# Kernel optimization log

Measured on AMD Instinct MI355X. Metric: run time of the kernel, lower is better.

The kernel has to match this reference:

```python
import math
import jax, jax.numpy as jnp
from jax import lax

D_MODEL = 1024
BATCH = 8
SEQ = 4096
DEPTH = 4

GRID_W = 64
CTX_LEN = 256
N_MIXERS = 3
D_FF = 4 * D_MODEL
NORM_EPS = 1e-6
N_MOD = 6
S5_GROUP = 16
S5_GROUPS = D_MODEL // S5_GROUP
S5_STATE = 64
S5_DT_MIN = 1e-3
S5_DT_MAX = 1e-1
DIFF_HEAD_DIM = 64
DIFF_HEADS = D_MODEL // (2 * DIFF_HEAD_DIM)
DIFF_V_DIM = 2 * DIFF_HEAD_DIM
ROPE_BASE = 10000.0
Q_BLOCK = 128
FOURIER_GROUPS = 4
FOURIER_CH = D_MODEL // FOURIER_GROUPS
N_S5_LAYERS = (DEPTH + 2) // 3
N_DIFF_LAYERS = (DEPTH + 1) // 3
N_FOURIER_LAYERS = DEPTH // 3


def _rmsnorm(x, g):
    x32 = x.astype(jnp.float32)
    y = x32 * lax.rsqrt(jnp.mean(x32 * x32, axis=-1, keepdims=True) + NORM_EPS)
    return (y * g.astype(jnp.float32)).astype(x.dtype)


def _modulate(h, shift, scale):
    return h * (1 + scale) + shift


def _sqrelu_mlp(h, w1, w2):
    a = jax.nn.relu(h @ w1)
    return (a * a) @ w2


def _s5_discretize(lam_re, lam_im, log_dt, b_re, b_im):
    f32 = jnp.float32
    lam_re = lam_re.astype(f32)
    lam_im = lam_im.astype(f32)
    dt = jnp.exp(log_dt.astype(f32))[:, None]
    mag = jnp.exp(lam_re * dt)
    a_re = mag * jnp.cos(lam_im * dt)
    a_im = mag * jnp.sin(lam_im * dt)
    n_re = a_re - 1.0
    n_im = a_im
    den = lam_re * lam_re + lam_im * lam_im
    k_re = (n_re * lam_re + n_im * lam_im) / den
    k_im = (n_im * lam_re - n_re * lam_im) / den
    b_re = b_re.astype(f32)
    b_im = b_im.astype(f32)
    bb_re = k_re[..., None] * b_re - k_im[..., None] * b_im
    bb_im = k_re[..., None] * b_im + k_im[..., None] * b_re
    return a_re, a_im, bb_re, bb_im


def _complex_combine(e1, e2):
    a1r, a1i, b1r, b1i = e1
    a2r, a2i, b2r, b2i = e2
    return (a2r * a1r - a2i * a1i,
            a2r * a1i + a2i * a1r,
            a2r * b1r - a2i * b1i + b2r,
            a2r * b1i + a2i * b1r + b2i)


def _s5_states(u, a_re, a_im, bb_re, bb_im, h0, reverse):
    bu_re = jnp.einsum('blgh,gph->blgp', u, bb_re)
    bu_im = jnp.einsum('blgh,gph->blgp', u, bb_im)
    if reverse:
        bu_re = jnp.flip(bu_re, 1)
        bu_im = jnp.flip(bu_im, 1)
    shape = (1, u.shape[1]) + a_re.shape
    ar = jnp.broadcast_to(a_re, shape)
    ai = jnp.broadcast_to(a_im, shape)
    acr, aci, hr, hi = lax.associative_scan(_complex_combine, (ar, ai, bu_re, bu_im), axis=1)
    if h0 is not None:
        h0r = h0[0][:, None]
        h0i = h0[1][:, None]
        hr = hr + acr * h0r - aci * h0i
        hi = hi + acr * h0i + aci * h0r
    final = (hr[:, -1], hi[:, -1])
    if reverse:
        hr = jnp.flip(hr, 1)
        hi = jnp.flip(hi, 1)
    return hr, hi, final


def _s5_readout(s_re, s_im, c_re, c_im):
    return jnp.einsum('blgp,ghp->blgh', s_re, c_re) - jnp.einsum('blgp,ghp->blgh', s_im, c_im)


def _s5_output(y, u, d, w_glu, dtype):
    bsz, n = y.shape[:2]
    z = jax.nn.gelu(y.reshape(bsz, n, D_MODEL) + d.astype(jnp.float32) * u.reshape(bsz, n, D_MODEL))
    g = z.astype(dtype) @ w_glu
    return g[..., :D_MODEL] * jax.nn.sigmoid(g[..., D_MODEL:])


def _s5_mixer(h_lat, h_ctx, lam_re, lam_im, log_dt, b_re, b_im, c_re, c_im, d, w_glu, ctx_out):
    f32 = jnp.float32
    bsz, n_lat, _ = h_lat.shape
    n_ctx = h_ctx.shape[1]
    u_lat = h_lat.astype(f32).reshape(bsz, n_lat, S5_GROUPS, S5_GROUP)
    u_ctx = h_ctx.astype(f32).reshape(bsz, n_ctx, S5_GROUPS, S5_GROUP)
    ys_lat = []
    ys_ctx = []
    for direction in range(2):
        reverse = direction == 1
        a_re, a_im, bb_re, bb_im = _s5_discretize(lam_re[direction], lam_im[direction], log_dt[direction], b_re[direction], b_im[direction])
        cr = c_re[direction].astype(f32)
        ci = c_im[direction].astype(f32)
        s_re, s_im, final = _s5_states(u_ctx, a_re, a_im, bb_re, bb_im, None, reverse)
        if ctx_out:
            ys_ctx.append(_s5_readout(s_re, s_im, cr, ci))
        s_re, s_im, _ = _s5_states(u_lat, a_re, a_im, bb_re, bb_im, final, reverse)
        ys_lat.append(_s5_readout(s_re, s_im, cr, ci))
    out_lat = _s5_output(ys_lat[0] + ys_lat[1], u_lat, d, w_glu, h_lat.dtype)
    out_ctx = _s5_output(ys_ctx[0] + ys_ctx[1], u_ctx, d, w_glu, h_ctx.dtype) if ctx_out else None
    return out_lat, out_ctx


def _axial_rope_tables(n_tokens):
    f32 = jnp.float32
    rows = n_tokens // GRID_W
    row = jnp.repeat(jnp.arange(rows, dtype=f32), GRID_W)
    col = jnp.tile(jnp.arange(GRID_W, dtype=f32), rows)
    half = DIFF_HEAD_DIM // 2
    inv = jnp.power(ROPE_BASE, -jnp.arange(0, half, 2, dtype=f32) / half)
    ang_r = row[:, None] * inv
    ang_c = col[:, None] * inv
    ex = lambda a: a[:, None, None, :]
    return (ex(jnp.cos(ang_r)), ex(jnp.sin(ang_r)), ex(jnp.cos(ang_c)), ex(jnp.sin(ang_c)))


def _rot_half(xh, cos, sin):
    x1, x2 = jnp.split(xh, 2, axis=-1)
    return jnp.concatenate([x1 * cos - x2 * sin, x1 * sin + x2 * cos], axis=-1)


def _axial_rope(x, rope):
    cr, sr, cc, sc = rope
    half = DIFF_HEAD_DIM // 2
    xf = x.astype(jnp.float32)
    out = jnp.concatenate([_rot_half(xf[..., :half], cr, sr), _rot_half(xf[..., half:], cc, sc)], axis=-1)
    return out.astype(x.dtype)


def _diff_qkv(h, w_qkv, q_norm, k_norm):
    bsz, n, _ = h.shape
    q, k, v = jnp.split(h @ w_qkv, 3, axis=-1)
    q = _rmsnorm(q.reshape(bsz, n, DIFF_HEADS, 2, DIFF_HEAD_DIM), q_norm)
    k = _rmsnorm(k.reshape(bsz, n, DIFF_HEADS, 2, DIFF_HEAD_DIM), k_norm)
    v = v.reshape(bsz, n, DIFF_HEADS, DIFF_V_DIM)
    return q, k, v


def _diff_attend(q, k, v, lam):
    s = jnp.einsum('bqhcd,bkhcd->bhcqk', q, k, preferred_element_type=jnp.float32) * (DIFF_HEAD_DIM ** -0.5)
    p = jax.nn.softmax(s, axis=-1)
    w = p[:, :, 0] - lam * p[:, :, 1]
    return jnp.einsum('bhqk,bkhe->bqhe', w.astype(v.dtype), v)


def _diff_mixer(h_lat, h_ctx, rope, w_qkv, q_norm, k_norm, lam_params, subln, w_o, lam_init, ctx_out):
    bsz, n_lat, _ = h_lat.shape
    q_l, k_l, v_l = _diff_qkv(h_lat, w_qkv, q_norm, k_norm)
    q_c, k_c, v_c = _diff_qkv(h_ctx, w_qkv, q_norm, k_norm)
    q_l = _axial_rope(q_l, rope)
    k_l = _axial_rope(k_l, rope)
    lp = lam_params.astype(jnp.float32)
    lam = jnp.exp(jnp.sum(lp[0] * lp[1])) - jnp.exp(jnp.sum(lp[2] * lp[3])) + lam_init
    k_all = jnp.concatenate([k_l, k_c], axis=1)
    v_all = jnp.concatenate([v_l, v_c], axis=1)
    n_blocks = n_lat // Q_BLOCK
    qb = q_l.reshape(bsz, n_blocks, Q_BLOCK, DIFF_HEADS, 2, DIFF_HEAD_DIM).transpose(1, 0, 2, 3, 4, 5)
    o = lax.map(lambda qq: _diff_attend(qq, k_all, v_all, lam), qb)
    o_l = o.transpose(1, 0, 2, 3, 4).reshape(bsz, n_lat, DIFF_HEADS, DIFF_V_DIM)

    def finish(oo):
        oo = _rmsnorm(oo, subln) * (1.0 - lam_init)
        return oo.reshape(oo.shape[0], oo.shape[1], D_MODEL) @ w_o

    out_l = finish(o_l)
    out_c = finish(_diff_attend(q_c, k_c, v_c, lam)) if ctx_out else None
    return out_l, out_c


def _fourier_mixer(h, w_f, b_f):
    bsz, n, _ = h.shape
    hg = h.astype(jnp.float32).reshape(bsz, n, FOURIER_GROUPS, FOURIER_CH)
    f = jnp.fft.fft2(hg, axes=(1, 3), norm='ortho').real
    return f.reshape(bsz, n, D_MODEL).astype(h.dtype) @ w_f + b_f


def setup_inputs(seed: int = 0) -> dict:
    key = jax.random.key(seed)
    ks = jax.random.split(key, 32)
    f32 = jnp.float32
    D = D_MODEL
    G, P, H = S5_GROUPS, S5_STATE, S5_GROUP
    nA, nB, nC = N_S5_LAYERS, N_DIFF_LAYERS, N_FOURIER_LAYERS

    def nrm(k, shape, std):
        return std * jax.random.normal(k, shape, f32)

    n_idx = jnp.arange(P, dtype=f32)
    return {
        'x': nrm(ks[0], (BATCH, SEQ, D), 1.0),
        'c': nrm(ks[1], (BATCH, D), 1.0),
        'ctx': nrm(ks[2], (BATCH, CTX_LEN, D), 1.0),
        'c_ctx': nrm(ks[3], (D,), 1.0),
        'w_mod': nrm(ks[4], (DEPTH, D, N_MOD * D), 0.5 * D ** -0.5),
        'b_mod': nrm(ks[5], (DEPTH, N_MOD * D), 0.02),
        'norm_g': 1.0 + nrm(ks[6], (DEPTH, 2, D), 0.02),
        'mlp_w1': nrm(ks[7], (DEPTH, D, D_FF), D ** -0.5),
        'mlp_w2': nrm(ks[8], (DEPTH, D_FF, D), D_FF ** -0.5),
        's5_lambda_re': -0.5 + nrm(ks[9], (nA, 2, G, P), 0.01),
        's5_lambda_im': math.pi * n_idx + nrm(ks[10], (nA, 2, G, P), 0.01),
        's5_log_dt': jax.random.uniform(ks[11], (nA, 2, G), f32, math.log(S5_DT_MIN), math.log(S5_DT_MAX)),
        's5_b_re': nrm(ks[12], (nA, 2, G, P, H), (2.0 * H) ** -0.5),
        's5_b_im': nrm(ks[13], (nA, 2, G, P, H), (2.0 * H) ** -0.5),
        's5_c_re': nrm(ks[14], (nA, 2, G, H, P), (2.0 * P) ** -0.5),
        's5_c_im': nrm(ks[15], (nA, 2, G, H, P), (2.0 * P) ** -0.5),
        's5_d': nrm(ks[16], (nA, D), 1.0),
        's5_w_glu': nrm(ks[17], (nA, D, 2 * D), D ** -0.5),
        'diff_w_qkv': nrm(ks[18], (nB, D, 3 * D), D ** -0.5),
        'diff_q_norm': 1.0 + nrm(ks[19], (nB, DIFF_HEAD_DIM), 0.02),
        'diff_k_norm': 1.0 + nrm(ks[20], (nB, DIFF_HEAD_DIM), 0.02),
        'diff_lambda': nrm(ks[21], (nB, 4, DIFF_HEAD_DIM), 0.1),
        'diff_subln': 1.0 + nrm(ks[22], (nB, DIFF_V_DIM), 0.02),
        'diff_w_o': nrm(ks[23], (nB, D, D), D ** -0.5),
        'fourier_w': nrm(ks[24], (nC, D, D), D ** -0.5),
        'fourier_b': nrm(ks[25], (nC, D), 0.02),
    }


def reference(x, c, ctx, c_ctx, w_mod, b_mod, norm_g, mlp_w1, mlp_w2,
              s5_lambda_re, s5_lambda_im, s5_log_dt, s5_b_re, s5_b_im, s5_c_re, s5_c_im,
              s5_d, s5_w_glu, diff_w_qkv, diff_q_norm, diff_k_norm, diff_lambda, diff_subln,
              diff_w_o, fourier_w, fourier_b):
    n_lat = x.shape[1]
    rope = _axial_rope_tables(n_lat)
    cond_lat = jax.nn.silu(c)
    cond_ctx = jax.nn.silu(c_ctx)
    for i in range(DEPTH):
        last = i == DEPTH - 1
        mod_l = (cond_lat @ w_mod[i] + b_mod[i]).reshape(-1, N_MOD, 1, D_MODEL)
        mod_c = (cond_ctx @ w_mod[i] + b_mod[i]).reshape(N_MOD, D_MODEL)
        h_l = _modulate(_rmsnorm(x, norm_g[i, 0]), mod_l[:, 0], mod_l[:, 1])
        h_c = _modulate(_rmsnorm(ctx, norm_g[i, 0]), mod_c[0], mod_c[1])
        kind = i % N_MIXERS
        j = i // N_MIXERS
        if kind == 0:
            o_l, o_c = _s5_mixer(h_l, h_c, s5_lambda_re[j], s5_lambda_im[j], s5_log_dt[j],
                                 s5_b_re[j], s5_b_im[j], s5_c_re[j], s5_c_im[j], s5_d[j],
                                 s5_w_glu[j], not last)
        elif kind == 1:
            lam_init = 0.8 - 0.6 * math.exp(-0.3 * i)
            o_l, o_c = _diff_mixer(h_l, h_c, rope, diff_w_qkv[j], diff_q_norm[j], diff_k_norm[j],
                                   diff_lambda[j], diff_subln[j], diff_w_o[j], lam_init, not last)
# ... rest of the reference not shown
```

## Files before the change

kernel.hip:

```cpp
#include <hip/hip_runtime.h>
#include <hip/hip_cooperative_groups.h>
#include <cstdio>
#include <cstdint>
namespace cg = cooperative_groups;

#define LAS __attribute__((address_space(3)))
typedef unsigned short bf16_t;
typedef short bf16x8 __attribute__((ext_vector_type(8)));
typedef float f32x2 __attribute__((ext_vector_type(2)));
typedef float f32x4 __attribute__((ext_vector_type(4)));
typedef float f32x16 __attribute__((ext_vector_type(16)));
typedef unsigned u32x2 __attribute__((ext_vector_type(2)));
typedef unsigned u32x4 __attribute__((ext_vector_type(4)));
typedef __bf16 bf16x2_t __attribute__((ext_vector_type(2)));

__device__ __forceinline__ unsigned pk2(float lo, float hi) { f32x2 v = {lo, hi}; bf16x2_t b = __builtin_convertvector(v, bf16x2_t); return __builtin_bit_cast(unsigned, b); }
__device__ __forceinline__ float bflo(unsigned w) { return __uint_as_float(w << 16); }
__device__ __forceinline__ float bfhi(unsigned w) { return __uint_as_float(w & 0xffff0000u); }
__device__ __forceinline__ float shx(float v, int lane, int m) { return __int_as_float(__builtin_amdgcn_ds_bpermute((lane ^ m) << 2, __float_as_int(v))); }
__device__ __forceinline__ float wave_sum(float v, int lane) {
#pragma unroll
    for (int o = 1; o < 64; o <<= 1) v += shx(v, lane, o);
    return v;
}
__device__ __forceinline__ float xhalf_max(float v) { auto rr = __builtin_amdgcn_permlane32_swap(__float_as_uint(v), __float_as_uint(v), false, false); return fmaxf(__uint_as_float(rr[0]), __uint_as_float(rr[1])); }
__device__ __forceinline__ float xhalf_sum(float v) { auto rr = __builtin_amdgcn_permlane32_swap(__float_as_uint(v), __float_as_uint(v), false, false); return __uint_as_float(rr[0]) + __uint_as_float(rr[1]); }
__device__ __forceinline__ int fresh_tid(int wave0) { int l; asm volatile("v_mbcnt_lo_u32_b32 %0, -1, 0\n\tv_mbcnt_hi_u32_b32 %0, -1, %0" : "=v"(l)); return wave0 * 64 + l; }
#define LAUNDER_V(x) asm volatile("" : "+v"(x))
__device__ __forceinline__ float max3f(float a, float b, float c) { float r; asm("v_max3_f32 %0, %1, %2, %3" : "=v"(r) : "v"(a), "v"(b), "v"(c)); return r; }
__device__ __forceinline__ float sigmoidf_(float x) { return 1.0f / (1.0f + __expf(-x)); }
__device__ __forceinline__ float gelu_tanh(float x) { const float u = 0.7978845608028654f * (x + 0.044715f * x * x * x); return x * sigmoidf_(2.0f * u); }

constexpr int D = 1024, TL = 32768, TC = 2048, TA = TL + TC, DFF = 4096, NMOD = 6;
constexpr int NCH = 1088;
constexpr int UGP = 768;
constexpr float EPS = 1e-6f;
constexpr float LAM_INIT = 0.35550906759f;
constexpr float QSCALE = 0.125f * 1.4426950408889634f;
#ifndef REP_MASK
#define REP_MASK 0
#endif
#define NREP(bit) ((REP_MASK >> (bit)) & 1 ? 2 : 1)
#ifndef ATT_THR
#define ATT_THR 16.0f
#endif

constexpr size_t MiB = 1u << 20;
constexpr size_t WS_W1T = 0, WS_W2T = 32 * MiB, WS_GLUT = 64 * MiB, WS_QKVT = 72 * MiB, WS_WOT = 78 * MiB, WS_FWT = 80 * MiB;
constexpr size_t WS_ZERO = 474 * MiB, WS_CTL = 475 * MiB, CTL_BYTES = 16384;
constexpr size_t WS_PART = 476 * MiB;
constexpr int KSPLIT = 8;
constexpr size_t WS_MOD = 82 * MiB, WS_KTAB = 83 * MiB, WS_XCTX = 91 * MiB, WS_HN = 99 * MiB, WS_H = 202 * MiB, WS_END = 474 * MiB;
constexpr size_t WS_SLOC = WS_H, WS_W1S = WS_H + 68 * MiB, WS_W3S = WS_H + 84 * MiB, WS_Z = WS_H + 132 * MiB;
constexpr size_t WS_QK = WS_H, WS_VT = WS_H + 136 * MiB;
constexpr size_t WS_PQT = WS_H, WS_PQC = WS_H + 128 * MiB, WS_B2 = WS_H + 136 * MiB, WS_CS = WS_H + 264 * MiB, WS_CN256 = WS_H + 265 * MiB, WS_W1M = WS_H + 266 * MiB, WS_W2M = WS_H + 267 * MiB;

constexpr int LDS_BYTES = 147456;

struct Params {
    const float *x, *c, *ctx, *c_ctx, *w_mod, *b_mod, *norm_g, *mlp_w1, *mlp_w2;
    const float *s5_lre, *s5_lim, *s5_ldt, *s5_bre, *s5_bim, *s5_cre, *s5_cim, *s5_d, *s5_wglu;
    const float *wqkv, *qn, *kn, *dlam, *subln, *wo, *fw, *fb;
    float* out; unsigned char* ws;
    int ph_lo, ph_hi;
};

namespace pg8 {
constexpr int BM = 256, BK = 64, HALF = 128, HTB = HALF * BK * 2, STAGE_BYTES = 8 * HTB, NXCD = 8, WGM = 8;
__host__ __device__ __forceinline__ int lds_byte(int r, int c) { const int st = (r >> 4) * 2 + (c >> 5), rr = r & 15, cc = c & 31, ob = rr * 64 + cc * 2; return st * 1024 + (ob ^ (((ob >> 9) & 1) << 5)); }
__host__ __device__ __forceinline__ void stage_rc(int b, int& R, int& C) { const int st = b / 1024, sb = b % 1024, swz = sb ^ (((sb >> 9) & 1) << 5); R = (st >> 1) * 16 + swz / 64; C = (st & 1) * 32 + (swz % 64) / 2; }
__host__ __device__ __forceinline__ int perm32(int rho) { const int n = rho >> 4, i = rho & 15; return 8 * (i >> 2) + 4 * n + (i & 3); }

struct Unit { int pm, pn, pb; };
struct Gemm { const bf16_t* A; const bf16_t* Bt; int lda, ldb, K; size_t batchA, batchB; };
struct Sched {
    int nM, nN, nwg, G, c;
    int pm0;
    __device__ __forceinline__ void init(int nM_, int nN_, int nB_, int pm0_ = 0, int coff = 0) { nM = nM_; nN = nN_; nwg = nM_ * nN_ * nB_; G = gridDim.x; c = (blockIdx.x + coff) % gridDim.x; pm0 = pm0_; }
    __device__ __forceinline__ bool next(int i, Unit& u) const {
        const long L = (long)i * G + c; if (L >= nwg) return false;
        int wgid = (int)L; { const int q = nwg / NXCD, r = nwg % NXCD, xcd = wgid % NXCD, off = wgid / NXCD; wgid = (xcd < r ? xcd * (q + 1) : r * (q + 1) + (xcd - r) * q) + off; }
        const int upb = nM * nN; u.pb = wgid / upb; const int w = wgid - u.pb * upb;
        const int nig = WGM * nN, gid = w / nig, fm = gid * WGM, gsz = (nM - fm) < WGM ? (nM - fm) : WGM;
        u.pm = pm0 + fm + ((w % nig) % gsz); u.pn = (w % nig) / gsz; return true;
// ... 153 lines not shown
#pragma unroll
            for (int n = 0; n < 2; ++n) nw[bj][n] = *(const f32x4*)(nwp + 32 * bj + 16 * n);
        float invf[4];
#pragma unroll
        for (int i = 0; i < 4; ++i) invf[i] = __builtin_amdgcn_exp2f(-(float)(4 * fq + i) * 0.8304820237218406f) * 0.15915494309189535f;
        const float qs = isq ? QSCALE : 1.f;
#pragma unroll
        for (int ai = 0; ai < 2; ++ai)
#pragma unroll
            for (int m = 0; m < 4; ++m) { const int row = u.pm * BM + ai * HALF + wr * 64 + m * 16 + fr;
                float ss = 0.f;
#pragma unroll
                for (int bj = 0; bj < 2; ++bj)
#pragma unroll
                    for (int n = 0; n < 2; ++n) { const f32x4 a = acc[ai][bj][m][n]; ss += (a[0] * a[0] + a[1] * a[1]) + (a[2] * a[2] + a[3] * a[3]); }
                ss += shx(ss, lane, 16); ss += shx(ss, lane, 32);
                const float rstd = rsqrtf(ss * (1.f / 64.f) + EPS) ;
                const int l = row & 4095; const float posr = (float)(l >> 6), posc = (float)(l & 63);
                bf16_t* op = QKo + (size_t)row * 2048 + hc * 64 + 4 * fq;
#pragma unroll
                for (int bj = 0; bj < 2; ++bj) { f32x4 x1 = acc[ai][bj][m][0] * rstd * nw[bj][0], x2 = acc[ai][bj][m][1] * rstd * nw[bj][1];
                    if (row < TL) { const float pos = bj ? posc : posr;
#pragma unroll
                        for (int i = 0; i < 4; ++i) { const float rev = pos * invf[i]; const float cs = __builtin_amdgcn_cosf(rev), sn = __builtin_amdgcn_sinf(rev);
                            const float a = x1[i], b = x2[i]; x1[i] = a * cs - b * sn; x2[i] = a * sn + b * cs; } }
                    x1 *= qs; x2 *= qs;
                    *(u32x2*)(op + 32 * bj) = (u32x2){pk2(x1[0], x1[1]), pk2(x1[2], x1[3])};
                    *(u32x2*)(op + 32 * bj + 16) = (u32x2){pk2(x2[0], x2[1]), pk2(x2[2], x2[3])}; } }
    }
};

struct EpiPart {
    static constexpr bool PERM = false;
    bf16_t* P;
    __device__ __forceinline__ void operator()(const Acc& acc, const Unit& u, int wr, int wc, int fr, int fq) const {
        LAUNDER_V(fr); LAUNDER_V(fq);
        const int col0 = u.pn * BM + wc * 32 + 4 * fq;
#pragma unroll
        for (int ai = 0; ai < 2; ++ai)
#pragma unroll
            for (int m = 0; m < 4; ++m) { bf16_t* rp = P + ((size_t)u.pb * TC + (u.pm - 128) * BM + ai * HALF + wr * 64 + m * 16 + fr) * D + col0;
#pragma unroll
                for (int bj = 0; bj < 2; ++bj)
#pragma unroll
                    for (int n = 0; n < 2; ++n) { const f32x4 v = acc[ai][bj][m][n]; *(u32x2*)(rp + bj * HALF + n * 16) = (u32x2){pk2(v[0], v[1]), pk2(v[2], v[3])}; } }
    }
};

struct EpiGlu {
    static constexpr bool PERM = false;
    const float* base_lat; const float* base_ctx; float* out_lat; float* out_ctx; const float* gate;
    __device__ __forceinline__ void operator()(const Acc& acc, const Unit& u, int wr, int wc, int fr, int fq) const {
        LAUNDER_V(fr); LAUNDER_V(fq);
        const float* bp; float* op; int rbase, mi;
        if (u.pm < 128) { bp = base_lat; op = out_lat; rbase = u.pm * BM; mi = u.pm >> 4; } else { bp = base_ctx; op = out_ctx; rbase = (u.pm - 128) * BM; mi = 8; }
        const int col0 = u.pn * HALF + wc * 32 + 4 * fq;
        f32x4 gv[2];
#pragma unroll
        for (int n = 0; n < 2; ++n) gv[n] = *(const f32x4*)(gate + mi * (NMOD * D) + col0 + n * 16);
#pragma unroll
        for (int ai = 0; ai < 2; ++ai)
#pragma unroll
            for (int m = 0; m < 4; ++m) { const size_t off = (size_t)(rbase + ai * HALF + wr * 64 + m * 16 + fr) * D + col0;
#pragma unroll
                for (int n = 0; n < 2; ++n) { const f32x4 xv = *(const f32x4*)(bp + off + n * 16); const f32x4 v = acc[ai][0][m][n], gt = acc[ai][1][m][n]; f32x4 o;
#pragma unroll
                    for (int e = 0; e < 4; ++e) o[e] = xv[e] + gv[n][e] * v[e] * sigmoidf_(gt[e]);
                    *(f32x4*)(op + off + n * 16) = o; } }
    }
};

struct EpiSloc {
    static constexpr bool PERM = false;
    float* S;
    __device__ __forceinline__ void operator()(const Acc& acc, const Unit& u, int wr, int wc, int fr, int fq) const {
        LAUNDER_V(fr); LAUNDER_V(fq);
        const int col0 = wc * 32 + 4 * fq;
#pragma unroll
// ... 81 lines not shown
};

struct EpiFft2 {
    static constexpr bool PERM = true;
    bf16_t* F;
    __device__ __forceinline__ void operator()(const Acc& acc, const Unit& u, int wr, int wc, int fr, int fq) const {
        LAUNDER_V(fr); LAUNDER_V(fq);
        if (wr != 0) return;
#pragma unroll
        for (int m = 0; m < 4; ++m) { const int m1 = 16 * m + fr;
#pragma unroll
            for (int bj = 0; bj < 2; ++bj) { const int n0 = u.pn * BM + bj * HALF + wc * 32 + 8 * fq; const int c = n0 & 1023, m2 = (n0 >> 10) & 63, b = n0 >> 16;
                const f32x4 v0 = acc[0][bj][m][0], v1 = acc[0][bj][m][1];
                *(u32x4*)(F + (size_t)(b * 4096 + 64 * m1 + m2) * D + c) = (u32x4){pk2(v0[0], v0[1]), pk2(v0[2], v0[3]), pk2(v1[0], v1[1]), pk2(v1[2], v1[3])}; } }
    }
};
}

__device__ __forceinline__ void transpose_item(const float* W, int K, int N, bf16_t* WT, int glu, LAS float* scr, int item, int lane) {
    const int nblk = N / 32, kb = item / nblk, nb = item % nblk, k0 = 64 * kb, n0 = 32 * nb;
#pragma unroll 8
    for (int i = 0; i < 32; ++i) { const int kk = 2 * i + (lane >> 5); scr[kk * 33 + (lane & 31)] = W[(size_t)(k0 + kk) * N + n0 + (lane & 31)]; }
    asm volatile("s_waitcnt lgkmcnt(0)" ::: "memory");
    const int n0p = glu == 1 ? (((n0 & 1023) >> 7) * 256 + (n0 >> 10) * 128 + (n0 & 127))
                  : (glu == 2 && n0 < 2048) ? ((n0 & ~255) | (((n0 >> 5) & 1) << 7) | (((n0 >> 6) & 3) << 5)) : n0;
    const int c = lane & 7;
#pragma unroll
    for (int j = 0; j < 4; ++j) { const int n = (lane >> 3) + 8 * j; const LAS float* s = scr + (8 * c) * 33 + n;
        u32x4 o; o.x = pk2(s[0 * 33], s[1 * 33]); o.y = pk2(s[2 * 33], s[3 * 33]); o.z = pk2(s[4 * 33], s[5 * 33]); o.w = pk2(s[6 * 33], s[7 * 33]);
        *(u32x4*)(WT + (size_t)(n0p + n) * K + k0 + 8 * c) = o; }
    asm volatile("s_waitcnt lgkmcnt(0)" ::: "memory");
}

__device__ __forceinline__ const float* xrow_ptr(const float* xl, const float* xc, int row) { return row < TL ? xl + (size_t)row * D : xc + (size_t)(row - TL) * D; }

struct CtxFix { const bf16_t* part; const float* pgate; const float* pbias; float* xw; };
__device__ __forceinline__ void norm_rows_tok(const float* xl, const float* xc, const float* g, const float* modl  , int sidx, bf16_t* out, int nrows, int gw, int ngw, int lane, bool perm64, const CtxFix fx) {
    for (int row = gw; row < nrows; row += ngw) {
        const f32x4* xr = (const f32x4*)xrow_ptr(xl, xc, row) + lane;
        f32x4 v[4]; float ss = 0.f;
#pragma unroll
        for (int j = 0; j < 4; ++j) v[j] = xr[64 * j];
        if (fx.part && row >= TL) {
#pragma unroll
            for (int j = 0; j < 4; ++j) { const int c = 4 * lane + 256 * j; f32x4 s = fx.pbias ? *(const f32x4*)(fx.pbias + c) : (f32x4){0.f, 0.f, 0.f, 0.f};
#pragma unroll
                for (int k = 0; k < KSPLIT; ++k) { const u32x2 w = *(const u32x2*)(fx.part + ((size_t)k * TC + (row - TL)) * D + c); s += (f32x4){bflo(w.x), bfhi(w.x), bflo(w.y), bfhi(w.y)}; }
                v[j] += *(const f32x4*)(fx.pgate + c) * s;
                *(f32x4*)(fx.xw + (size_t)(row - TL) * D + c) = v[j]; } }
#pragma unroll
        for (int j = 0; j < 4; ++j) ss += (v[j].x * v[j].x + v[j].y * v[j].y) + (v[j].z * v[j].z + v[j].w * v[j].w);
        const float rstd = rsqrtf(wave_sum(ss, lane) * (1.f / D) + EPS);
        const int mi = row < TL ? row >> 12 : 8;
        const float* sh = modl + mi * (NMOD * D) + sidx * D; const float* sc = sh + D;
        const int orow = (perm64 && row < TL) ? ((row & ~4095) | ((row & 63) << 6) | ((row & 4095) >> 6)) : row;
        unsigned long long* o8 = (unsigned long long*)(out + (size_t)orow * D) + lane;
#pragma unroll
        for (int j = 0; j < 4; ++j) { const int c = 4 * lane + 256 * j; const f32x4 gg = *(const f32x4*)(g + c), s1 = *(const f32x4*)(sc + c), s0 = *(const f32x4*)(sh + c);
            f32x4 y;
#pragma unroll
            for (int e = 0; e < 4; ++e) y[e] = v[j][e] * rstd * gg[e] * (1.f + s1[e]) + s0[e];
            o8[64 * j] = (unsigned long long)pk2(y[0], y[1]) | ((unsigned long long)pk2(y[2], y[3]) << 32); }
    }
}
__device__ __forceinline__ void norm_rows_s5(const float* xl, const float* xc, const float* g, const float* modl, bf16_t* ug, int gw, int ngw, int lane, const CtxFix fx) {
    for (int row = gw; row < TA; row += ngw) {
        const f32x4* xr = (const f32x4*)xrow_ptr(xl, xc, row) + 4 * lane;
        f32x4 v[4]; float ss = 0.f;
#pragma unroll
        for (int j = 0; j < 4; ++j) v[j] = xr[j];
        if (fx.part && row >= TL) {
#pragma unroll
            for (int j = 0; j < 4; ++j) { const int c = 16 * lane + 4 * j; f32x4 s = fx.pbias ? *(const f32x4*)(fx.pbias + c) : (f32x4){0.f, 0.f, 0.f, 0.f};
#pragma unroll
                for (int k = 0; k < KSPLIT; ++k) { const u32x2 w = *(const u32x2*)(fx.part + ((size_t)k * TC + (row - TL)) * D + c); s += (f32x4){bflo(w.x), bfhi(w.x), bflo(w.y), bfhi(w.y)}; }
                v[j] += *(const f32x4*)(fx.pgate + c) * s;
                *(f32x4*)(fx.xw + (size_t)(row - TL) * D + c) = v[j]; } }
#pragma unroll
        for (int j = 0; j < 4; ++j) ss += (v[j].x * v[j].x + v[j].y * v[j].y) + (v[j].z * v[j].z + v[j].w * v[j].w);
        const float rstd = rsqrtf(wave_sum(ss, lane) * (1.f / D) + EPS);
        int mi, b, pos; if (row < TL) { b = row >> 12; pos = 256 + (row & 4095); mi = b; } else { b = (row - TL) >> 8; pos = (row - TL) & 255; mi = 8; }
        const float* sh = modl + mi * (NMOD * D); const float* sc = sh + D;
        const int chunk = b * 136 + (pos >> 5), s = pos & 31;
        unsigned w[8];
#pragma unroll
        for (int j = 0; j < 4; ++j) { const int c = 16 * lane + 4 * j; const f32x4 gg = *(const f32x4*)(g + c), s1 = *(const f32x4*)(sc + c), s0 = *(const f32x4*)(sh + c);
            f32x4 y;
#pragma unroll
            for (int e = 0; e < 4; ++e) y[e] = v[j][e] * rstd * gg[e] * (1.f + s1[e]) + s0[e];
            w[2 * j] = pk2(y[0], y[1]); w[2 * j + 1] = pk2(y[2], y[3]); }
        u32x4* op = (u32x4*)(ug + ((size_t)lane * NCH + chunk) * UGP + s * 16);
        op[0] = (u32x4){w[0], w[1], w[2], w[3]}; op[1] = (u32x4){w[4], w[5], w[6], w[7]};
    }
}

__device__ __forceinline__ void cpow(float lr_dt, float li_dt, float k, float& re, float& im) {
    const float mag = __expf(k * lr_dt); const float rev = k * li_dt * 0.15915494309189535f;
    re = mag * __builtin_amdgcn_cosf(rev); im = mag * __builtin_amdgcn_sinf(rev);
}
__device__ __forceinline__ void s5_kcoef(float lr, float li, float dt, float& kr, float& ki) {
    const float th = li * dt; const float rv = th * 0.15915494309189535f;
    const float c = __builtin_amdgcn_cosf(rv), s = __builtin_amdgcn_sinf(rv), sh = __builtin_amdgcn_sinf(0.5f * rv);
    const float em1 = expm1f(lr * dt);
    const float nre = em1 * c - 2.f * sh * sh, nim = (em1 + 1.f) * s;
    const float den = lr * lr + li * li;
    kr = (nre * lr + nim * li) / den; ki = (nim * lr - nre * li) / den;
}

// ... 53 lines not shown
        } else {
            XB_SPIN(xb_ld(&bar[XB_XGEN(b.x)]) == gen, bar);
            __builtin_amdgcn_fence(__ATOMIC_ACQUIRE, "agent");
            asm volatile("s_waitcnt vmcnt(0)" ::: "memory");
        }
    }
    __syncthreads();
}

__global__ void __launch_bounds__(512) mega_fwd(Params p) {
    extern __shared__ __attribute__((aligned(16))) unsigned char lds_raw[];
    LAS unsigned char* lds = (LAS unsigned char*)lds_raw;
    cg::grid_group grid = cg::this_grid();
    const int G = gridDim.x, bid = blockIdx.x, NGW = G * 8;
    const int wave0 = __builtin_amdgcn_readfirstlane(threadIdx.x >> 6);
#define FRESH_IDS const int tid = fresh_tid(wave0), lane = tid & 63, wave = __builtin_amdgcn_readfirstlane(tid >> 6), gw = bid * 8 + wave; (void)lane; (void)gw
    unsigned char* ws = p.ws;
    bf16_t* W1T = (bf16_t*)(ws + WS_W1T); bf16_t* W2T = (bf16_t*)(ws + WS_W2T); bf16_t* GLUT = (bf16_t*)(ws + WS_GLUT);
    bf16_t* QKVT = (bf16_t*)(ws + WS_QKVT); bf16_t* WOT = (bf16_t*)(ws + WS_WOT); bf16_t* FWT = (bf16_t*)(ws + WS_FWT);
    float* MOD = (float*)(ws + WS_MOD); float* KTAB = (float*)(ws + WS_KTAB); float* XCTX = (float*)(ws + WS_XCTX);
    bf16_t* HN = (bf16_t*)(ws + WS_HN); bf16_t* HB = (bf16_t*)(ws + WS_H);
    int ph = 0;
#define PH_ON (ph >= p.ph_lo && ph < p.ph_hi)
    volatile LAS unsigned* bst = (volatile LAS unsigned*)(lds + LDS_BYTES - 64);
    if (threadIdx.x < 2) bst[threadIdx.x] = 0u;
    __syncthreads();
    const XcdBarrier xbar = xcd_barrier_post((unsigned*)(ws + WS_CTL), bst);
#define PH_END do { if (ph >= p.ph_lo && ph + 1 < p.ph_hi) { for (int r_ = 0; r_ < NREP(8); ++r_) { if (ph == 0) grid.sync(); else xcd_barrier(xbar); } } ++ph; } while (0)

    if (PH_ON) {
        FRESH_IDS;
        {
            LAS float* scr = (LAS float*)(lds + wave * 16384);
            constexpr int I_W1 = 16 * 128, I_W2 = 64 * 32, I_GLU = 16 * 64, I_QKV = 16 * 96, I_SQ = 16 * 32;
            constexpr int NIT = 4 * (I_W1 + I_W2) + 2 * I_GLU + I_QKV + 2 * I_SQ;
            for (int it = gw; it < NIT; it += NGW) {
                int r = it;
                if (r < 4 * I_W1) { const int l = r / I_W1; transpose_item(p.mlp_w1 + (size_t)l * D * DFF, D, DFF, W1T + (size_t)l * D * DFF, 0, scr, r % I_W1, lane); continue; } r -= 4 * I_W1;
                if (r < 4 * I_W2) { const int l = r / I_W2; transpose_item(p.mlp_w2 + (size_t)l * D * DFF, DFF, D, W2T + (size_t)l * D * DFF, 0, scr, r % I_W2, lane); continue; } r -= 4 * I_W2;
                if (r < 2 * I_GLU) { const int l = r / I_GLU; transpose_item(p.s5_wglu + (size_t)l * D * 2 * D, D, 2 * D, GLUT + (size_t)l * D * 2 * D, 1, scr, r % I_GLU, lane); continue; } r -= 2 * I_GLU;
                if (r < I_QKV) { transpose_item(p.wqkv, D, 3 * D, QKVT, 2, scr, r, lane); continue; } r -= I_QKV;
                if (r < I_SQ) { transpose_item(p.wo, D, D, WOT, 0, scr, r, lane); continue; } r -= I_SQ;
                transpose_item(p.fw, D, D, FWT, 0, scr, r, lane);
            }
        }
        if (REP_MASK) { for (int e = bid * 512 + tid; e < 9 * NMOD * D; e += G * 512) ((float*)(ws + WS_ZERO))[e] = 0.f; }
        __syncthreads();
        {
            LAS float* sc = (LAS float*)lds;
            LAS float* red = (LAS float*)(lds + 9 * 4096);
            for (int e = tid; e < 9 * D; e += 512) { const float v = e < 8 * D ? p.c[e] : p.c_ctx[e - 8 * D]; sc[e] = v * sigmoidf_(v); }
            __syncthreads();
            const int col = tid & 63, kp = tid >> 6;
            for (int item = bid; item < 4 * 96; item += G) {
                const int i = item / 96, nb = item % 96;
                float a[9];
#pragma unroll
                for (int r = 0; r < 9; ++r) a[r] = 0.f;
                const float* wp = p.w_mod + ((size_t)i * D + kp * 128) * (NMOD * D) + nb * 64 + col;
#pragma unroll 8
                for (int k = 0; k < 128; ++k) { const float w = wp[(size_t)k * (NMOD * D)];
#pragma unroll
                    for (int r = 0; r < 9; ++r) a[r] += sc[r * D + kp * 128 + k] * w; }
#pragma unroll
                for (int r = 0; r < 9; ++r) red[(kp * 64 + col) * 9 + r] = a[r];
                __syncthreads();
                for (int e = tid; e < 576; e += 512) { const int r = e >> 6, cc = e & 63; float s = p.b_mod[i * (NMOD * D) + nb * 64 + cc];
#pragma unroll
                    for (int q = 0; q < 8; ++q) s += red[(q * 64 + cc) * 9 + r];
                    MOD[((size_t)i * 9 + r) * (NMOD * D) + nb * 64 + cc] = s; }
                __syncthreads();
            }
        }
        {
            LAS float* Bb = (LAS float*)lds;
            LAS float* Cc = (LAS float*)(lds + 8192);
            LAS float* ap = (LAS float*)(lds + 16384);
            for (int item = bid; item < 256; item += G) {
                const int j = item >> 7, g = (item >> 1) & 63, dir = item & 1;
                const int pg = (j * 2 + dir) * 64 + g;
                const float dt = __expf(p.s5_ldt[pg]);
                __syncthreads();
                for (int e = tid; e < 1024; e += 512) { const int pp = e >> 4, h = e & 15; float kr, ki; s5_kcoef(p.s5_lre[pg * 64 + pp], p.s5_lim[pg * 64 + pp], dt, kr, ki);
                    const float br = p.s5_bre[((size_t)pg * 64 + pp) * 16 + h], bi = p.s5_bim[((size_t)pg * 64 + pp) * 16 + h];
                    Bb[e * 2] = kr * br - ki * bi; Bb[e * 2 + 1] = kr * bi + ki * br;
                    const int h2 = e >> 6, p2 = e & 63; Cc[e * 2] = p.s5_cre[((size_t)pg * 16 + h2) * 64 + p2]; Cc[e * 2 + 1] = p.s5_cim[((size_t)pg * 16 + h2) * 64 + p2]; }
                for (int e = tid; e < 2048; e += 512) { const int tau = e >> 6, pp = e & 63; float re, im; cpow(p.s5_lre[pg * 64 + pp] * dt, p.s5_lim[pg * 64 + pp] * dt, (float)tau, re, im); ap[e * 2] = re; ap[e * 2 + 1] = im; }
                __syncthreads();
                const int hh = tid & 255, h = hh >> 4, hp = hh & 15, th = tid >> 8;
                float a[16];
#pragma unroll
                for (int q = 0; q < 16; ++q) a[q] = 0.f;
                for (int pp = 0; pp < 64; ++pp) { const float cr = Cc[(h * 64 + pp) * 2], ci = Cc[(h * 64 + pp) * 2 + 1], br = Bb[(pp * 16 + hp) * 2], bi = Bb[(pp * 16 + hp) * 2 + 1];
                    const float cbr = cr * br - ci * bi, cbi = cr * bi + ci * br;
#pragma unroll
                    for (int q = 0; q < 16; ++q) { const float ar = ap[((th * 16 + q) * 64 + pp) * 2], ai = ap[((th * 16 + q) * 64 + pp) * 2 + 1]; a[q] += cbr * ar - cbi * ai; } }
#pragma unroll
                for (int q = 0; q < 16; ++q) KTAB[((((size_t)j * 64 + g) * 2 + dir) * 32 + th * 16 + q) * 256 + hh] = a[q];
            }
            __syncthreads();
        }
    }
    PH_END;

    for (int li = 0; li < 4; ++li) {
        const int kind = li % 3, jj = li / 3; const bool last = (li == 3);
        const float* xl = li == 0 ? p.x : p.out; const float* xc = li == 0 ? p.ctx : XCTX;
        const float* modl = MOD + (size_t)li * 9 * (NMOD * D);
        const float* ng = p.norm_g + (size_t)li * 2 * D;
        bf16_t* PART = (bf16_t*)(ws + WS_PART);
        const CtxFix fxA{li > 0 ? PART : nullptr, MOD + ((size_t)(li - 1) * 9 + 8) * (NMOD * D) + 5 * D, nullptr, XCTX};
        const CtxFix fxF{(kind != 0 && !last) ? PART : nullptr, modl + 8 * (NMOD * D) + 2 * D, kind == 2 ? p.fb : nullptr, XCTX};

        if (PH_ON) {
            FRESH_IDS;
            if (kind == 0) {
                for (int rep = 0; rep < NREP(3); ++rep) norm_rows_s5(xl, xc, ng, modl, HN, gw, NGW, lane, fxA);
                bf16_t* W1S = (bf16_t*)(ws + WS_W1S); bf16_t* W3S = (bf16_t*)(ws + WS_W3S);
                LAS float* apf = (LAS float*)lds;
                LAS float* apb = (LAS float*)(lds + 16896);
                LAS float* Cf = (LAS float*)(lds + 33792);
                LAS float* Cb = (LAS float*)(lds + 41984);
                LAS float* Bbf = (LAS float*)(lds + 50176);
                LAS float* Bbb = (LAS float*)(lds + 58368);
                for (int item = bid; item < 256; item += G) {
                    const int g = item >> 2, tq = item & 3;
                    __syncthreads();
                    for (int e = tid; e < 2 * 33 * 64; e += 512) { const int dir = e / (33 * 64), r = e % (33 * 64), k = r >> 6, pp = r & 63; const int pg = (jj * 2 + dir) * 64 + g;
                        const float dt = __expf(p.s5_ldt[pg]); float re, im; cpow(p.s5_lre[pg * 64 + pp] * dt, p.s5_lim[pg * 64 + pp] * dt, (float)k, re, im);
                        LAS float* d = dir ? apb : apf; d[r * 2] = re; d[r * 2 + 1] = im; }
                    for (int e = tid; e < 2048; e += 512) { const int dir = e >> 10, r = e & 1023; const int pg = (jj * 2 + dir) * 64 + g;
                        { const int h2 = r >> 6, p2 = r & 63; LAS float* d = dir ? Cb : Cf; d[r * 2] = p.s5_cre[((size_t)pg * 16 + h2) * 64 + p2]; d[r * 2 + 1] = p.s5_cim[((size_t)pg * 16 + h2) * 64 + p2]; }
                        { const int pp = r >> 4, h = r & 15; const float dt = __expf(p.s5_ldt[pg]); float kr, ki; s5_kcoef(p.s5_lre[pg * 64 + pp], p.s5_lim[pg * 64 + pp], dt, kr, ki);
                          const float br = p.s5_bre[((size_t)pg * 64 + pp) * 16 + h], bi = p.s5_bim[((size_t)pg * 64 + pp) * 16 + h];
                          LAS float* d = dir ? Bbb : Bbf; d[r * 2] = kr * br - ki * bi; d[r * 2 + 1] = kr * bi + ki * br; } }
                    __syncthreads();
                    for (int e = tid; e < 4096; e += 512) { const int ee = tq * 4096 + e; const int hh = ee & 1, s = (ee >> 1) & 31, pp = (ee >> 6) & 63, ri = (ee >> 12) & 1, dir = ee >> 13;
                        const int ex = dir ? s : 31 - s; const LAS float* apd = dir ? apb : apf; const LAS float* bd = dir ? Bbb : Bbf;
                        const float ar = apd[(ex * 64 + pp) * 2], ai = apd[(ex * 64 + pp) * 2 + 1];
                        float v[8];
#pragma unroll
                        for (int i = 0; i < 8; ++i) { const float br = bd[(pp * 16 + hh * 8 + i) * 2], bi = bd[(pp * 16 + hh * 8 + i) * 2 + 1]; v[i] = ri ? ar * bi + ai * br : ar * br - ai * bi; }
                        *(u32x4*)(W1S + ((size_t)(g * 256 + dir * 128 + ri * 64 + pp)) * 512 + s * 16 + hh * 8) = (u32x4){pk2(v[0], v[1]), pk2(v[2], v[3]), pk2(v[4], v[5]), pk2(v[6], v[7])}; }
// ... 276 lines not shown
                { pg8::Gemm g{(const bf16_t*)(ws + WS_W1M), (const bf16_t*)(ws + WS_PQT), 128, 128, 128, 0, 0};
                  pg8::Sched S; S.init(1, 2048, 1); pg8::EpiFft1 E{(bf16_t*)(ws + WS_B2)}; pg8::gemm_phase(lds, g, S, E, wave0); }
                { pg8::Gemm g{(const bf16_t*)(ws + WS_CN256), (const bf16_t*)(ws + WS_PQC), 512, 512, 512, 0, (size_t)1024 * 512};
                  pg8::Sched S; S.init(1, 4, 8); pg8::EpiStore<0> E{HN + (size_t)TL * D, D, (size_t)256 * D}; pg8::gemm_phase(lds, g, S, E, wave0); }
            }
            PH_END;
            if (PH_ON) {
                pg8::Gemm g{(const bf16_t*)(ws + WS_W2M), (const bf16_t*)(ws + WS_B2), 128, 128, 128, 0, 0};
                pg8::Sched S; S.init(1, 2048, 1); pg8::EpiFft2 E{HN}; pg8::gemm_phase(lds, g, S, E, wave0);
            }
            PH_END;
        }
        if (kind != 0) {
            if (PH_ON) {
                { pg8::Gemm g{HN, kind == 1 ? WOT : FWT, D, D, D, 0, 0};
                  pg8::Sched S; S.init(128, 4, 1);
                  pg8::EpiResid E{xl, xc, p.out, XCTX, modl + 2 * D, kind == 2 ? p.fb : nullptr};
                  pg8::gemm_phase(lds, g, S, E, wave0); }
                if (!last) { pg8::Gemm g{HN, kind == 1 ? WOT : FWT, D, D, D / KSPLIT, (size_t)(D / KSPLIT), (size_t)(D / KSPLIT)};
                  pg8::Sched S; S.init(8, 4, KSPLIT, 128);
                  pg8::EpiPart E{PART};
                  pg8::gemm_phase(lds, g, S, E, wave0); }
            }
            PH_END;
        }
        if (PH_ON) { FRESH_IDS; for (int rep = 0; rep < NREP(3); ++rep) norm_rows_tok(p.out, XCTX, ng + D, modl, 3, HN, last ? TL : TA, gw, NGW, lane, false, fxF); }
        PH_END;
        if (PH_ON) {
            for (int rep = 0; rep < NREP(0); ++rep) {
            pg8::Gemm g{HN, W1T + (size_t)li * D * DFF, D, D, D, 0, 0};
            pg8::Sched S; S.init(last ? 128 : 136, 16, 1);
            pg8::EpiStore<1> E{HB, DFF, 0};
            pg8::gemm_phase(lds, g, S, E, wave0); }
        }
        PH_END;
        if (PH_ON) {
            if (!last) { pg8::Gemm g{HB, W2T + (size_t)li * D * DFF, DFF, DFF, DFF / KSPLIT, (size_t)(DFF / KSPLIT), (size_t)(DFF / KSPLIT)};
              pg8::Sched S; S.init(8, 4, KSPLIT, 128);
              pg8::EpiPart E{PART};
              pg8::gemm_phase(lds, g, S, E, wave0); }
            for (int rep = 0; rep < NREP(1); ++rep) {
            pg8::Gemm g{HB, W2T + (size_t)li * D * DFF, DFF, DFF, DFF, 0, 0};
            pg8::Sched S; S.init(128, 4, 1);
            pg8::EpiResid E{p.out, XCTX, p.out, XCTX, (rep + 1 < NREP(1)) ? (const float*)(ws + WS_ZERO) : modl + 5 * D, nullptr};
            pg8::gemm_phase(lds, g, S, E, wave0); }
        }
        PH_END;
    }
}

extern "C" void kernel_launch(void* const* d_in, const int* in_sizes, int n_in, void* d_out, int out_size, void* d_ws, size_t ws_size, hipStream_t stream) {
    static int grid = 0;
    if (grid == 0) {
        int dev = 0, cus = 0, per_cu = 0;
        hipGetDevice(&dev);
        hipDeviceGetAttribute(&cus, hipDeviceAttributeMultiprocessorCount, dev);
        hipFuncSetAttribute((const void*)mega_fwd, hipFuncAttributeMaxDynamicSharedMemorySize, LDS_BYTES);
        hipOccupancyMaxActiveBlocksPerMultiprocessor(&per_cu, (const void*)mega_fwd, 512, LDS_BYTES);
        if (per_cu < 1) per_cu = 1;
        grid = cus * per_cu;
        if (ws_size < WS_END) fprintf(stderr, "kernel_launch: workspace too small: %zu < %zu\n", ws_size, (size_t)WS_END);
    }
    (void)hipMemsetAsync((char*)d_ws + WS_CTL, 0, CTL_BYTES, stream);
    Params p{};
    const float** f = (const float**)&p;
    for (int i = 0; i < 26; ++i) f[i] = (const float*)d_in[i];
    p.out = (float*)d_out; p.ws = (unsigned char*)d_ws; p.ph_lo = 0; p.ph_hi = 1000;
    void* args[] = {&p};
    hipError_t e = hipLaunchCooperativeKernel((const void*)mega_fwd, dim3(grid), dim3(512), args, LDS_BYTES, stream);
    if (e != hipSuccess) fprintf(stderr, "cooperative launch failed: %s (grid %d)\n", hipGetErrorString(e), grid);
}
```

Before: 5.319 ms.

## Defer per-layer weight transposes into idle GEMM tail blocks and use fp32 split-K partials

The upfront transpose of all layers' weights is cut back to layer-0 MLP and the first GLU. Later layers' W1, W2, QKV, WO, Fourier and GLU transposes are spread into the tail of the previous layer's MLP GEMM phases, running on blocks that have no GEMM tile left. Context-path split-K drops from 8 to 4 and the partials are stored in fp32 instead of bf16. This trades a serial prologue for overlapped work, but it adds load to those phases and doubles the partial-sum write bytes per split.

```diff
diff --git a/kernel.hip b/kernel.hip
--- a/kernel.hip
+++ b/kernel.hip
@@ -49,7 +49,7 @@
 constexpr size_t WS_W1T = 0, WS_W2T = 32 * MiB, WS_GLUT = 64 * MiB, WS_QKVT = 72 * MiB, WS_WOT = 78 * MiB, WS_FWT = 80 * MiB;
 constexpr size_t WS_ZERO = 474 * MiB, WS_CTL = 475 * MiB, CTL_BYTES = 16384;
 constexpr size_t WS_PART = 476 * MiB;
-constexpr int KSPLIT = 8;
+constexpr int KSPLIT = 4;
 constexpr size_t WS_MOD = 82 * MiB, WS_KTAB = 83 * MiB, WS_XCTX = 91 * MiB, WS_HN = 99 * MiB, WS_H = 202 * MiB, WS_END = 474 * MiB;
 constexpr size_t WS_SLOC = WS_H, WS_W1S = WS_H + 68 * MiB, WS_W3S = WS_H + 84 * MiB, WS_Z = WS_H + 132 * MiB;
 constexpr size_t WS_QK = WS_H, WS_VT = WS_H + 136 * MiB;
@@ -269,18 +269,18 @@
 
 struct EpiPart {
     static constexpr bool PERM = false;
-    bf16_t* P;
+    float* P;
     __device__ __forceinline__ void operator()(const Acc& acc, const Unit& u, int wr, int wc, int fr, int fq) const {
         LAUNDER_V(fr); LAUNDER_V(fq);
         const int col0 = u.pn * BM + wc * 32 + 4 * fq;
 #pragma unroll
         for (int ai = 0; ai < 2; ++ai)
 #pragma unroll
-            for (int m = 0; m < 4; ++m) { bf16_t* rp = P + ((size_t)u.pb * TC + (u.pm - 128) * BM + ai * HALF + wr * 64 + m * 16 + fr) * D + col0;
+            for (int m = 0; m < 4; ++m) { float* rp = P + ((size_t)u.pb * TC + (u.pm - 128) * BM + ai * HALF + wr * 64 + m * 16 + fr) * D + col0;
 #pragma unroll
                 for (int bj = 0; bj < 2; ++bj)
 #pragma unroll
-                    for (int n = 0; n < 2; ++n) { const f32x4 v = acc[ai][bj][m][n]; *(u32x2*)(rp + bj * HALF + n * 16) = (u32x2){pk2(v[0], v[1]), pk2(v[2], v[3])}; } }
+                    for (int n = 0; n < 2; ++n) *(f32x4*)(rp + bj * HALF + n * 16) = acc[ai][bj][m][n]; }
     }
 };
 
@@ -428,9 +428,20 @@
     asm volatile("s_waitcnt lgkmcnt(0)" ::: "memory");
 }
 
+
+struct TJob { const float* W; bf16_t* WT; int K, N, mode, nitems; };
+__device__ __forceinline__ void run_tjobs(const TJob& a, const TJob& b, const TJob& c, LAS float* scr, int gw, int ngw, int lane) {
+    const int n = a.nitems + b.nitems + c.nitems;
+    for (int it = gw; it < n; it += ngw) {
+        int r = it;
+        if (r < a.nitems) { transpose_item(a.W, a.K, a.N, a.WT, a.mode, scr, r, lane); continue; } r -= a.nitems;
+        if (r < b.nitems) { transpose_item(b.W, b.K, b.N, b.WT, b.mode, scr, r, lane); continue; } r -= b.nitems;
+        transpose_item(c.W, c.K, c.N, c.WT, c.mode, scr, r, lane);
+    }
+}
 __device__ __forceinline__ const float* xrow_ptr(const float* xl, const float* xc, int row) { return row < TL ? xl + (size_t)row * D : xc + (size_t)(row - TL) * D; }
 
-struct CtxFix { const bf16_t* part; const float* pgate; const float* pbias; float* xw; };
+struct CtxFix { const float* part; const float* pgate; const float* pbias; float* xw; };
 __device__ __forceinline__ void norm_rows_tok(const float* xl, const float* xc, const float* g, const float* modl  , int sidx, bf16_t* out, int nrows, int gw, int ngw, int lane, bool perm64, const CtxFix fx) {
     for (int row = gw; row < nrows; row += ngw) {
         const f32x4* xr = (const f32x4*)xrow_ptr(xl, xc, row) + lane;
@@ -441,7 +452,7 @@
 #pragma unroll
             for (int j = 0; j < 4; ++j) { const int c = 4 * lane + 256 * j; f32x4 s = fx.pbias ? *(const f32x4*)(fx.pbias + c) : (f32x4){0.f, 0.f, 0.f, 0.f};
 #pragma unroll
-                for (int k = 0; k < KSPLIT; ++k) { const u32x2 w = *(const u32x2*)(fx.part + ((size_t)k * TC + (row - TL)) * D + c); s += (f32x4){bflo(w.x), bfhi(w.x), bflo(w.y), bfhi(w.y)}; }
+                for (int k = 0; k < KSPLIT; ++k) s += *(const f32x4*)(fx.part + ((size_t)k * TC + (row - TL)) * D + c);
                 v[j] += *(const f32x4*)(fx.pgate + c) * s;
                 *(f32x4*)(fx.xw + (size_t)(row - TL) * D + c) = v[j]; } }
 #pragma unroll
@@ -469,7 +480,7 @@
 #pragma unroll
             for (int j = 0; j < 4; ++j) { const int c = 16 * lane + 4 * j; f32x4 s = fx.pbias ? *(const f32x4*)(fx.pbias + c) : (f32x4){0.f, 0.f, 0.f, 0.f};
 #pragma unroll
-                for (int k = 0; k < KSPLIT; ++k) { const u32x2 w = *(const u32x2*)(fx.part + ((size_t)k * TC + (row - TL)) * D + c); s += (f32x4){bflo(w.x), bfhi(w.x), bflo(w.y), bfhi(w.y)}; }
+                for (int k = 0; k < KSPLIT; ++k) s += *(const f32x4*)(fx.part + ((size_t)k * TC + (row - TL)) * D + c);
                 v[j] += *(const f32x4*)(fx.pgate + c) * s;
                 *(f32x4*)(fx.xw + (size_t)(row - TL) * D + c) = v[j]; } }
 #pragma unroll
@@ -589,17 +600,8 @@
         FRESH_IDS;
         {
             LAS float* scr = (LAS float*)(lds + wave * 16384);
-            constexpr int I_W1 = 16 * 128, I_W2 = 64 * 32, I_GLU = 16 * 64, I_QKV = 16 * 96, I_SQ = 16 * 32;
-            constexpr int NIT = 4 * (I_W1 + I_W2) + 2 * I_GLU + I_QKV + 2 * I_SQ;
-            for (int it = gw; it < NIT; it += NGW) {
-                int r = it;
-                if (r < 4 * I_W1) { const int l = r / I_W1; transpose_item(p.mlp_w1 + (size_t)l * D * DFF, D, DFF, W1T + (size_t)l * D * DFF, 0, scr, r % I_W1, lane); continue; } r -= 4 * I_W1;
-                if (r < 4 * I_W2) { const int l = r / I_W2; transpose_item(p.mlp_w2 + (size_t)l * D * DFF, DFF, D, W2T + (size_t)l * D * DFF, 0, scr, r % I_W2, lane); continue; } r -= 4 * I_W2;
-                if (r < 2 * I_GLU) { const int l = r / I_GLU; transpose_item(p.s5_wglu + (size_t)l * D * 2 * D, D, 2 * D, GLUT + (size_t)l * D * 2 * D, 1, scr, r % I_GLU, lane); continue; } r -= 2 * I_GLU;
-                if (r < I_QKV) { transpose_item(p.wqkv, D, 3 * D, QKVT, 2, scr, r, lane); continue; } r -= I_QKV;
-                if (r < I_SQ) { transpose_item(p.wo, D, D, WOT, 0, scr, r, lane); continue; } r -= I_SQ;
-                transpose_item(p.fw, D, D, FWT, 0, scr, r, lane);
-            }
+            const TJob ja{p.mlp_w1, W1T, D, DFF, 0, 16 * 128}, jb{p.mlp_w2, W2T, DFF, D, 0, 64 * 32}, jc{p.s5_wglu, GLUT, D, 2 * D, 1, 16 * 64};
+            run_tjobs(ja, jb, jc, scr, gw, NGW, lane);
         }
         if (REP_MASK) { for (int e = bid * 512 + tid; e < 9 * NMOD * D; e += G * 512) ((float*)(ws + WS_ZERO))[e] = 0.f; }
         __syncthreads();
@@ -665,7 +667,7 @@
         const float* xl = li == 0 ? p.x : p.out; const float* xc = li == 0 ? p.ctx : XCTX;
         const float* modl = MOD + (size_t)li * 9 * (NMOD * D);
         const float* ng = p.norm_g + (size_t)li * 2 * D;
-        bf16_t* PART = (bf16_t*)(ws + WS_PART);
+        float* PART = (float*)(ws + WS_PART);
         const CtxFix fxA{li > 0 ? PART : nullptr, MOD + ((size_t)(li - 1) * 9 + 8) * (NMOD * D) + 5 * D, nullptr, XCTX};
         const CtxFix fxF{(kind != 0 && !last) ? PART : nullptr, modl + 8 * (NMOD * D) + 2 * D, kind == 2 ? p.fb : nullptr, XCTX};
 
@@ -1008,13 +1010,34 @@
             pg8::Sched S; S.init(last ? 128 : 136, 16, 1);
             pg8::EpiStore<1> E{HB, DFF, 0};
             pg8::gemm_phase(lds, g, S, E, wave0); }
+            if (!last) {
+                const int first = (136 * 16) % G;
+                if (bid >= first) { FRESH_IDS;
+                    const int gw2 = (bid - first) * 8 + wave, ngw2 = (G - first) * 8;
+                    LAS float* scr = (LAS float*)(lds + wave * 16384);
+                    const int ln = li + 1;
+                    const TJob jw1{p.mlp_w1 + (size_t)ln * D * DFF, W1T + (size_t)ln * D * DFF, D, DFF, 0, 16 * 128};
+                    TJob jx{p.wqkv, QKVT, D, 3 * D, 2, 16 * 96}, jy{p.wo, WOT, D, D, 0, 16 * 32};
+                    if (ln == 2) { jx = TJob{p.fw, FWT, D, D, 0, 16 * 32}; jy.nitems = 0; }
+                    if (ln == 3) { jx = TJob{p.s5_wglu + (size_t)D * 2 * D, GLUT + (size_t)D * 2 * D, D, 2 * D, 1, 16 * 64}; jy.nitems = 0; }
+                    run_tjobs(jx, jy, jw1, scr, gw2, ngw2, lane);
+                }
+            }
         }
         PH_END;
         if (PH_ON) {
             if (!last) { pg8::Gemm g{HB, W2T + (size_t)li * D * DFF, DFF, DFF, DFF / KSPLIT, (size_t)(DFF / KSPLIT), (size_t)(DFF / KSPLIT)};
               pg8::Sched S; S.init(8, 4, KSPLIT, 128);
               pg8::EpiPart E{PART};
-              pg8::gemm_phase(lds, g, S, E, wave0); }
+              pg8::gemm_phase(lds, g, S, E, wave0);
+              const int first = (8 * 4 * KSPLIT) % G;
+              if (bid >= first) { FRESH_IDS;
+                  const int gw2 = (bid - first) * 8 + wave, ngw2 = (G - first) * 8;
+                  LAS float* scr = (LAS float*)(lds + wave * 16384);
+                  const int ln = li + 1;
+                  const TJob jw2{p.mlp_w2 + (size_t)ln * D * DFF, W2T + (size_t)ln * D * DFF, DFF, D, 0, 64 * 32}; TJob jz = jw2; jz.nitems = 0;
+                  run_tjobs(jw2, jz, jz, scr, gw2, ngw2, lane);
+                  __syncthreads(); } }
             for (int rep = 0; rep < NREP(1); ++rep) {
             pg8::Gemm g{HB, W2T + (size_t)li * D * DFF, DFF, DFF, DFF, 0, 0};
             pg8::Sched S; S.init(128, 4, 1);
```

New measurement: 5.300 ms, median of 2. No clear change (-0.4%).
